# Kernel tuning notes

Measured on AMD Instinct MI355X. Metric: run time of the kernel, lower is better.

## Reference

```python
"""Four-layer hybrid post-norm decoder trunk (interleaved token mixers, macaron SwiGLU, DeepNorm).

Layer i uses token mixer (i mod 3): 0 = DSA sparse attention with a lightweight token indexer
and gathered top-k keys, 1 = FoX forgetting attention, 2 = DeepSeek-V3-style multi-head latent
attention. Every layer is: half-step SwiGLU FFN -> token mixer -> half-step SwiGLU FFN, each
sub-layer wrapped as x <- LayerNorm(ALPHA * x + sublayer(x)).

Inputs : x (BATCH, SEQ, D_MODEL) float32 plus the learned parameters built in setup_inputs().
Output : (BATCH, SEQ, D_MODEL) float32.
"""
import jax, jax.numpy as jnp
from jax import lax

D_MODEL = 1024
BATCH = 8
SEQ = 4096
DEPTH = 4

N_MIXERS = 3
HEAD_DIM = 64
N_HEADS = D_MODEL // HEAD_DIM
MIX_WIDTH = N_HEADS * HEAD_DIM
ROT_DIM = HEAD_DIM // 4
ROPE_THETA = 500000.0
Q_BLOCK = 128
IDX_HEADS = 8
IDX_DIM = 64
IDX_ROT = IDX_DIM // 4
TOPK_MAX = 256
DSA_BLOCK = 32
FOX_HEADS = N_HEADS
MLA_HEADS = N_HEADS
MLA_NOPE = 64
MLA_ROPE = 32
MLA_V = 64
Q_LORA = 384
KV_LORA = 256
D_FF = 2816
ALPHA = (2.0 * DEPTH) ** 0.25
BETA = (8.0 * DEPTH) ** -0.25
LN_EPS = 1e-5
RMS_EPS = 1e-6
N_DSA = (DEPTH + 2) // 3
N_FOX = (DEPTH + 1) // 3
N_MLA = DEPTH // 3
DSA_IN = 3 * MIX_WIDTH + IDX_HEADS * IDX_DIM + IDX_DIM + IDX_HEADS
FOX_IN = 3 * MIX_WIDTH + FOX_HEADS
MLA_IN = Q_LORA + KV_LORA + MLA_ROPE


def layer_norm(x, g, b):
    xf = x.astype(jnp.float32)
    mu = jnp.mean(xf, axis=-1, keepdims=True)
    var = jnp.mean(jnp.square(xf - mu), axis=-1, keepdims=True)
    return ((xf - mu) * lax.rsqrt(var + LN_EPS) * g.astype(jnp.float32) + b.astype(jnp.float32)).astype(x.dtype)


def rms_norm(x, g):
    xf = x.astype(jnp.float32)
    ms = jnp.mean(jnp.square(xf), axis=-1, keepdims=True)
    return (xf * lax.rsqrt(ms + RMS_EPS) * g.astype(jnp.float32)).astype(x.dtype)


def rope_tables(seq_len, dim):
    inv = ROPE_THETA ** (-jnp.arange(0, dim, 2, dtype=jnp.float32) / dim)
    ang = jnp.arange(seq_len, dtype=jnp.float32)[:, None] * inv[None, :]
    return jnp.cos(ang), jnp.sin(ang)


def apply_rope(x, cos, sin):
    half = x.shape[-1] // 2
    x1, x2 = x[..., :half], x[..., half:]
    c = cos[None, :, None, :].astype(x.dtype)
    s = sin[None, :, None, :].astype(x.dtype)
    return jnp.concatenate([x1 * c - x2 * s, x1 * s + x2 * c], axis=-1)


def partial_rope(x, cos, sin, rot):
    return jnp.concatenate([apply_rope(x[..., :rot], cos, sin), x[..., rot:]], axis=-1)


def swiglu(x, w13, w2):
    gate, up = jnp.split(x @ w13, 2, axis=-1)
    return (jax.nn.silu(gate) * up) @ w2


def causal_block_attention(q, k, v, scale, cum=None):
    """Causal softmax attention swept over 128-query blocks against the visible key prefix.
    q, k: (B, S, H, dk); v: (B, S, H, dv); cum: optional (B, H, S) cumulative log-forget."""
    S = q.shape[1]
    outs = []
    for i in range(S // Q_BLOCK):
        lo, hi = i * Q_BLOCK, (i + 1) * Q_BLOCK
        s = jnp.einsum('bqhd,bkhd->bhqk', q[:, lo:hi], k[:, :hi]).astype(jnp.float32) * scale
        if cum is not None:
            s = s + cum[:, :, lo:hi, None] - cum[:, :, None, :hi]
        mask = jnp.arange(lo, hi)[:, None] >= jnp.arange(hi)[None, :]
        p = jax.nn.softmax(jnp.where(mask, s, -jnp.inf), axis=-1).astype(v.dtype)
        outs.append(jnp.einsum('bhqk,bkhd->bqhd', p, v[:, :hi]))
    return jnp.concatenate(outs, axis=1)


def dsa_mixer(x, w_in, w_out, cos_p, sin_p):
    """DSA: indexer I[t,s] = sum_h w[t,h] relu(q_idx[t,h].k_idx[s]); keep top-k causal keys,
    gather them and run multi-head softmax attention (partial rotary) over the gathered set."""
    B, S, _ = x.shape
    d = MIX_WIDTH
    di = IDX_HEADS * IDX_DIM
    q, k, v, qi, ki, wi = jnp.split(x @ w_in, [d, 2 * d, 3 * d, 3 * d + di, 3 * d + di + IDX_DIM], axis=-1)
    q = partial_rope(q.reshape(B, S, N_HEADS, HEAD_DIM), cos_p, sin_p, ROT_DIM)
    k = partial_rope(k.reshape(B, S, N_HEADS, HEAD_DIM), cos_p, sin_p, ROT_DIM)
    v = v.reshape(B, S, N_HEADS, HEAD_DIM)
    qi = partial_rope(qi.reshape(B, S, IDX_HEADS, IDX_DIM), cos_p, sin_p, IDX_ROT)
    ki = partial_rope(ki.reshape(B, S, 1, IDX_DIM), cos_p, sin_p, IDX_ROT)[:, :, 0]
    wi = wi.astype(jnp.float32) * (IDX_HEADS ** -0.5)
    topk = min(TOPK_MAX, S // 4)
    scale = HEAD_DIM ** -0.5
    key_pos = jnp.arange(S)

    def block(i):
        lo = i * DSA_BLOCK
        t = lo + jnp.arange(DSA_BLOCK)
        qb = lax.dynamic_slice_in_dim(q, lo, DSA_BLOCK, axis=1)
        qib = lax.dynamic_slice_in_dim(qi, lo, DSA_BLOCK, axis=1)
        wib = lax.dynamic_slice_in_dim(wi, lo, DSA_BLOCK, axis=1)
        dots = jnp.einsum('bqhd,bkd->bqhk', qib, ki).astype(jnp.float32) * (IDX_DIM ** -0.5)
        idx_score = jnp.einsum('bqh,bqhk->bqk', wib, jax.nn.relu(dots))
        idx_score = jnp.where(t[:, None] >= key_pos[None, :], idx_score, -jnp.inf)
        _, sel = lax.top_k(idx_score, topk)
        ks = jax.vmap(lambda kk, ii: kk[ii])(k, sel)
        vs = jax.vmap(lambda vv, ii: vv[ii])(v, sel)
        logits = jnp.einsum('bqhd,bqkhd->bhqk', qb, ks).astype(jnp.float32) * scale
        valid = sel <= t[None, :, None]
        p = jax.nn.softmax(jnp.where(valid[:, None], logits, -jnp.inf), axis=-1).astype(v.dtype)
        return jnp.einsum('bhqk,bqkhd->bqhd', p, vs)

    out = lax.map(block, jnp.arange(S // DSA_BLOCK))
    out = jnp.transpose(out, (1, 0, 2, 3, 4)).reshape(B, S, d)
    return out @ w_out


def fox_mixer(x, w_in, b_f, w_out):
    """FoX forgetting attention: per-head forget gates f_j = sigmoid(w_f.x_j + b_f), logits carry
    the cumulative log-forget bias; no rotary in these heads."""
    B, S, _ = x.shape
    d = MIX_WIDTH
    q, k, v, f = jnp.split(x @ w_in, [d, 2 * d, 3 * d], axis=-1)
    q = q.reshape(B, S, FOX_HEADS, HEAD_DIM)
    k = k.reshape(B, S, FOX_HEADS, HEAD_DIM)
    v = v.reshape(B, S, FOX_HEADS, HEAD_DIM)
    log_f = jax.nn.log_sigmoid(f.astype(jnp.float32) + b_f.astype(jnp.float32))
    cum = jnp.transpose(jnp.cumsum(log_f, axis=1), (0, 2, 1))
    o = causal_block_attention(q, k, v, HEAD_DIM ** -0.5, cum)
    return o.reshape(B, S, d) @ w_out


def mla_mixer(x, w_dqkv, q_norm_g, w_uq, kv_norm_g, w_ukv, w_out, cos_m, sin_m):
    """Multi-head latent attention: low-rank q and kv latents (RMS-normed), per-head up-projection,
    decoupled rotary query parts and a single shared rotary key."""
    B, S, _ = x.shape
    cq, ckv, k_rope = jnp.split(x @ w_dqkv, [Q_LORA, Q_LORA + KV_LORA], axis=-1)
    q = (rms_norm(cq, q_norm_g) @ w_uq).reshape(B, S, MLA_HEADS, MLA_NOPE + MLA_ROPE)
    q_nope, q_rope = q[..., :MLA_NOPE], apply_rope(q[..., MLA_NOPE:], cos_m, sin_m)
    kv = (rms_norm(ckv, kv_norm_g) @ w_ukv).reshape(B, S, MLA_HEADS, MLA_NOPE + MLA_V)
    k_nope, v = kv[..., :MLA_NOPE], kv[..., MLA_NOPE:]
    k_rope = apply_rope(k_rope[:, :, None, :], cos_m, sin_m)
    q = jnp.concatenate([q_nope, q_rope], axis=-1)
    k = jnp.concatenate([k_nope, jnp.broadcast_to(k_rope, (B, S, MLA_HEADS, MLA_ROPE))], axis=-1)
    o = causal_block_attention(q, k, v, (MLA_NOPE + MLA_ROPE) ** -0.5)
    return o.reshape(B, S, MLA_HEADS * MLA_V) @ w_out


def setup_inputs(seed: int = 0) -> dict:
    key = jax.random.key(seed)
    ks = jax.random.split(key, 20)
    nrm = lambda k, shape, fan_in, s=1.0: jax.random.normal(k, shape, jnp.float32) * (fan_in ** -0.5) * s
    x = jax.random.normal(ks[0], (BATCH, SEQ, D_MODEL), jnp.float32)
    ffn1_w13 = nrm(ks[1], (DEPTH, D_MODEL, 2 * D_FF), D_MODEL)
    ffn1_w2 = nrm(ks[2], (DEPTH, D_FF, D_MODEL), D_FF, BETA)
    ffn2_w13 = nrm(ks[3], (DEPTH, D_MODEL, 2 * D_FF), D_MODEL)
    ffn2_w2 = nrm(ks[4], (DEPTH, D_FF, D_MODEL), D_FF, BETA)
    ln_g = 1.0 + 0.02 * jax.random.normal(ks[5], (DEPTH, 3, D_MODEL), jnp.float32)
    ln_b = 0.02 * jax.random.normal(ks[6], (DEPTH, 3, D_MODEL), jnp.float32)
    w_out = nrm(ks[7], (DEPTH, MIX_WIDTH, D_MODEL), MIX_WIDTH, BETA)
    dsa_w_in = nrm(ks[8], (N_DSA, D_MODEL, DSA_IN), D_MODEL)
    fox_w_in = nrm(ks[9], (N_FOX, D_MODEL, FOX_IN), D_MODEL)
    fox_b_f = (jnp.broadcast_to(jnp.linspace(1.0, 6.0, FOX_HEADS, dtype=jnp.float32), (N_FOX, FOX_HEADS))
               + 0.1 * jax.random.normal(ks[10], (N_FOX, FOX_HEADS), jnp.float32))
    mla_w_dqkv = nrm(ks[11], (N_MLA, D_MODEL, MLA_IN), D_MODEL)
    mla_q_norm_g = 1.0 + 0.02 * jax.random.normal(ks[12], (N_MLA, Q_LORA), jnp.float32)
    mla_w_uq = nrm(ks[13], (N_MLA, Q_LORA, MLA_HEADS * (MLA_NOPE + MLA_ROPE)), Q_LORA)
    mla_kv_norm_g = 1.0 + 0.02 * jax.random.normal(ks[14], (N_MLA, KV_LORA), jnp.float32)
    mla_w_ukv = nrm(ks[15], (N_MLA, KV_LORA, MLA_HEADS * (MLA_NOPE + MLA_V)), KV_LORA)
    return {"x": x, "ffn1_w13": ffn1_w13, "ffn1_w2": ffn1_w2, "ffn2_w13": ffn2_w13, "ffn2_w2": ffn2_w2,
            "ln_g": ln_g, "ln_b": ln_b, "w_out": w_out, "dsa_w_in": dsa_w_in, "fox_w_in": fox_w_in,
            "fox_b_f": fox_b_f, "mla_w_dqkv": mla_w_dqkv, "mla_q_norm_g": mla_q_norm_g,
            "mla_w_uq": mla_w_uq, "mla_kv_norm_g": mla_kv_norm_g, "mla_w_ukv": mla_w_ukv}


def reference(x, ffn1_w13, ffn1_w2, ffn2_w13, ffn2_w2, ln_g, ln_b, w_out, dsa_w_in, fox_w_in,
              fox_b_f, mla_w_dqkv, mla_q_norm_g, mla_w_uq, mla_kv_norm_g, mla_w_ukv):
    S = x.shape[1]
    cos_p, sin_p = rope_tables(S, ROT_DIM)
    cos_m, sin_m = rope_tables(S, MLA_ROPE)
    for i in range(DEPTH):
        x = layer_norm(ALPHA * x + 0.5 * swiglu(x, ffn1_w13[i], ffn1_w2[i]), ln_g[i, 0], ln_b[i, 0])
        kind, j = i % N_MIXERS, i // N_MIXERS
        if kind == 0:
            y = dsa_mixer(x, dsa_w_in[j], w_out[i], cos_p, sin_p)
        elif kind == 1:
            y = fox_mixer(x, fox_w_in[j], fox_b_f[j], w_out[i])
        else:
            y = mla_mixer(x, mla_w_dqkv[j], mla_q_norm_g[j], mla_w_uq[j], mla_kv_norm_g[j],
                          mla_w_ukv[j], w_out[i], cos_m, sin_m)
        x = layer_norm(ALPHA * x + y, ln_g[i, 1], ln_b[i, 1])
        x = layer_norm(ALPHA * x + 0.5 * swiglu(x, ffn2_w13[i], ffn2_w2[i]), ln_g[i, 2], ln_b[i, 2])
    return x
```

## Files before the change

kernel.hip:

```cpp
#include <hip/hip_runtime.h>
#include <hip/hip_cooperative_groups.h>
#include <cstdio>
#include <cstdint>
namespace cg = cooperative_groups;
#ifndef MK_MULTI
#define MK_MULTI 0
#endif
typedef __bf16 bf2_t __attribute__((ext_vector_type(2)));
typedef float f32x2_t __attribute__((ext_vector_type(2)));
__device__ __forceinline__ unsigned pk_bf16(float lo, float hi) { f32x2_t v = {lo, hi}; return __builtin_bit_cast(unsigned, __builtin_convertvector(v, bf2_t)); }
__device__ __forceinline__ float bf_lo(unsigned w) { return __uint_as_float(w << 16); }
__device__ __forceinline__ float bf_hi(unsigned w) { return __uint_as_float(w & 0xffff0000u); }
#define LOG2E 1.4426950408889634f
namespace pg8 {
#define PG8_LAS __attribute__((address_space(3)))
typedef unsigned short bf16_t;
typedef short bf16x8 __attribute__((ext_vector_type(8)));
typedef float f32x4 __attribute__((ext_vector_type(4)));
typedef unsigned u32x4 __attribute__((ext_vector_type(4)));
constexpr int BM = 256, BK = 64, HALF = 128, HTB = HALF * BK * 2  , STAGE_BYTES = 8 * HTB, NXCD = 8, WGM = 8;

__host__ __device__ __forceinline__ int lds_byte(int r, int c) { const int st = (r >> 4) * 2 + (c >> 5), rr = r & 15, cc = c & 31, ob = rr * 64 + cc * 2; return st * 1024 + (ob ^ (((ob >> 9) & 1) << 5)); }
__host__ __device__ __forceinline__ void stage_rc(int b, int& R, int& C) { const int st = b / 1024, sb = b % 1024, swz = sb ^ (((sb >> 9) & 1) << 5); R = (st >> 1) * 16 + swz / 64; C = (st & 1) * 32 + (swz % 64) / 2; }
__host__ __device__ __forceinline__ int perm32(int rho) { const int n = rho >> 4, i = rho & 15; return 8 * (i >> 2) + 4 * n + (i & 3); }
// ... 314 lines not shown
        else if (j < 20) { const int L = j - 16; W = p.in[7] + (size_t)L * 1024 * 1024; Nsrc = 1024; Npad = 1024; WT = (bf16_t*)(ws + WS_W + (size_t)L * W_LSTRIDE + WOUT_OFF); }
        else if (j < 22) { W = p.in[8] + (size_t)(j - 20) * 1024 * 3656; Nsrc = 3656; Npad = 3840; mode = 2; WT = (bf16_t*)(ws + WS_WDSA + (size_t)(j - 20) * WDSA_STRIDE); }
        else if (j == 22) { W = p.in[9]; Nsrc = 3088; Npad = 3328; WT = (bf16_t*)(ws + WS_WFOX); }
        else if (j == 23) { W = p.in[11]; Nsrc = 672; Npad = 768; WT = (bf16_t*)(ws + WS_WDQKV); }
        else if (j == 24) { W = p.in[13]; K = 384; Nsrc = 1536; Npad = 1536; mode = 4; gain = p.in[12]; WT = (bf16_t*)(ws + WS_WUQ); }
        else { W = p.in[15]; K = 256; Nsrc = 2048; Npad = 2048; mode = 5; gain = p.in[14]; WT = (bf16_t*)(ws + WS_WUKV); }
        const int nblk = Npad / 32, nitems = (K / 64) * nblk;
        for (int it = gw; it < nitems; it += NGW) transpose_item(W, K, Nsrc, WT, mode, gain, scr, it, nblk, lane);
    }
    { const f32x4* x4 = (const f32x4*)p.in[0]; f32x4* o4 = (f32x4*)p.out; u32x2* xb = (u32x2*)(ws + WS_XB);
      const int nth = G * 512;
      for (int i = bid * 512 + tid; i < M_TOK * DM / 4; i += nth) { const f32x4 v = x4[i]; o4[i] = v; u32x2 w; w.x = pk_bf16(v[0], v[1]); w.y = pk_bf16(v[2], v[3]); xb[i] = w; } }
    { float* csp = (float*)(ws + WS_CSP); float* csm = (float*)(ws + WS_CSM); const int nth = G * 512;
      for (int i = bid * 512 + tid; i < 32768 + 65536; i += nth) {
          int t, d; float inv; float* dst;
          if (i < 32768) { t = i >> 3; d = i & 7; inv = powf(500000.0f, -(float)d * 0.125f); dst = csp + (size_t)i * 2; }
          else { const int i2 = i - 32768; t = i2 >> 4; d = i2 & 15; inv = powf(500000.0f, -(float)d * 0.0625f); dst = csm + (size_t)i2 * 2; }
          const float ang = (float)t * inv; dst[0] = cosf(ang); dst[1] = sinf(ang); } }
}

__device__ __forceinline__ void ln_phase(float* X, bf16_t* XB, const float* g, const float* b, int G, int bid) {
    const int tid = opaque_tid(), lane = tid & 63, wid = __builtin_amdgcn_readfirstlane(tid >> 6);
    const int gw = bid * 8 + wid, NGW = G * 8;
    f32x4 gv[4], bv[4];
#pragma unroll
    for (int j = 0; j < 4; ++j) { gv[j] = ((const f32x4*)g)[lane + 64 * j]; bv[j] = ((const f32x4*)b)[lane + 64 * j]; }
    for (int row = gw; row < M_TOK; row += NGW) {
        f32x4* xr = (f32x4*)(X + (size_t)row * DM) + lane;
        f32x4 v[4]; float s = 0.f;
#pragma unroll
        for (int j = 0; j < 4; ++j) { v[j] = xr[64 * j]; s += (v[j][0] + v[j][1]) + (v[j][2] + v[j][3]); }
        const float mean = wave_sum(s) * (1.f / DM); float s2 = 0.f;
#pragma unroll
        for (int j = 0; j < 4; ++j) { v[j] = v[j] - mean; s2 += (v[j][0] * v[j][0] + v[j][1] * v[j][1]) + (v[j][2] * v[j][2] + v[j][3] * v[j][3]); }
        const float rstd = 1.f / sqrtf(wave_sum(s2) * (1.f / DM) + 1e-5f);
        u32x2* o8 = (u32x2*)(XB + (size_t)row * DM) + lane;
#pragma unroll
        for (int j = 0; j < 4; ++j) { const f32x4 y = v[j] * rstd * gv[j] + bv[j]; xr[64 * j] = y; u32x2 w; w.x = pk_bf16(y[0], y[1]); w.y = pk_bf16(y[2], y[3]); o8[64 * j] = w; }
    }
}

__device__ __forceinline__ void fox_scan_phase(LAS unsigned char* lds, const float* LF, float* CUM, int G, int bid) {
    const int tid = opaque_tid(), lane = tid & 63, wid = tid >> 6;
    LAS float* wt = (LAS float*)lds;
    for (int seq = bid; seq < 128; seq += G) {
        const int b = seq >> 4, h = seq & 15;
        float v[8]; float run = 0.f;
#pragma unroll
        for (int e = 0; e < 8; ++e) { run += LF[((size_t)b * SEQ + tid * 8 + e) * 16 + h]; v[e] = run; }
        float x = run;
#pragma unroll
        for (int o = 1; o < 64; o <<= 1) { const float y = __shfl_up(x, o); if (lane >= o) x += y; }
        if (lane == 63) wt[wid] = x;
        __syncthreads();
        float off = x - run;
        for (int w = 0; w < wid; ++w) off += wt[w];
        float* dst = CUM + (size_t)seq * SEQ + tid * 8;
        f32x4 o0 = {v[0] + off, v[1] + off, v[2] + off, v[3] + off}, o1 = {v[4] + off, v[5] + off, v[6] + off, v[7] + off};
        *(f32x4*)dst = o0; *(f32x4*)(dst + 4) = o1;
        __syncthreads();
    }
}

__device__ __forceinline__ void mla_norm_phase(const bf16_t* C, bf16_t* CQN, bf16_t* CKVN, bf16_t* KR, const float* csm, int G, int bid) {
    const int tid = opaque_tid(), lane = tid & 63, wid = __builtin_amdgcn_readfirstlane(tid >> 6);
    const int gw = bid * 8 + wid, NGW = G * 8;
    for (int row = gw; row < M_TOK; row += NGW) {
        const bf16_t* c = C + (size_t)row * 768;
        float q[8]; float s1 = 0.f;
        if (lane < 48) { const u32x4 r = *(const u32x4*)(c + lane * 8);
            q[0] = bf_lo(r.x); q[1] = bf_hi(r.x); q[2] = bf_lo(r.y); q[3] = bf_hi(r.y); q[4] = bf_lo(r.z); q[5] = bf_hi(r.z); q[6] = bf_lo(r.w); q[7] = bf_hi(r.w);
#pragma unroll
            for (int e = 0; e < 8; ++e) s1 += q[e] * q[e]; }
        else {
#pragma unroll
            for (int e = 0; e < 8; ++e) q[e] = 0.f; }
        const float rq = 1.0f / sqrtf(wave_sum(s1) * (1.f / 384.f) + 1e-6f);
        const u32x2 r2 = *(const u32x2*)(c + 384 + lane * 4);
        float k0 = bf_lo(r2.x), k1 = bf_hi(r2.x), k2 = bf_lo(r2.y), k3 = bf_hi(r2.y);
        const float rk = 1.0f / sqrtf(wave_sum(k0 * k0 + k1 * k1 + k2 * k2 + k3 * k3) * (1.f / 256.f) + 1e-6f);
        if (lane < 48) { u32x4 w; w.x = pk_bf16(q[0] * rq, q[1] * rq); w.y = pk_bf16(q[2] * rq, q[3] * rq); w.z = pk_bf16(q[4] * rq, q[5] * rq); w.w = pk_bf16(q[6] * rq, q[7] * rq);
            *(u32x4*)(CQN + (size_t)row * 384 + lane * 8) = w; }
        { u32x2 w; w.x = pk_bf16(k0 * rk, k1 * rk); w.y = pk_bf16(k2 * rk, k3 * rk); *(u32x2*)(CKVN + (size_t)row * 256 + lane * 4) = w; }
        if (lane < 16) { const int t = row & 4095; const float x1 = __uint_as_float((unsigned)c[640 + lane] << 16), x2 = __uint_as_float((unsigned)c[656 + lane] << 16);
            const float cs = csm[((size_t)t * 16 + lane) * 2], sn = csm[((size_t)t * 16 + lane) * 2 + 1];
            *(unsigned*)(KR + (size_t)row * 32 + 2 * lane) = pk_bf16(x1 * cs - x2 * sn, x1 * sn + x2 * cs); }
    }
}

#define MFMA32(a, b, c) __builtin_amdgcn_mfma_f32_32x32x16_bf16((a), (b), (c), 0, 0, 0)
template <int NV>
__device__ __forceinline__ void dsa_select(const LAS unsigned* row, int nch, int lane, unsigned long long* mrow) {
    unsigned v[NV];
#pragma unroll
    for (int c = 0; c < NV; ++c) v[c] = (c < nch) ? row[64 * c + lane] : 0u;
    unsigned T = 0u; bool exact = false;
    for (int bit = 31; bit >= 0; --bit) {
        const unsigned cand = T | (1u << bit); int cnt = 0;
#pragma unroll
        for (int c = 0; c < NV; ++c) { cnt += __popcll(__ballot(v[c] >= cand)); asm volatile("" : "+s"(cnt)); }
        if (cnt >= 256) { T = cand; if (cnt == 256) { exact = true; break; } }
    }
    int r = 1 << 30;
    if (!exact) { int ngt = 0;
#pragma unroll
        for (int c = 0; c < NV; ++c) { ngt += __popcll(__ballot(v[c] > T)); asm volatile("" : "+s"(ngt)); }
        r = 256 - ngt; }
    unsigned long long myword = 0ull;
#pragma unroll
    for (int c = 0; c < NV; ++c) {
        const unsigned long long gt = __ballot(v[c] > T); unsigned long long eq = __ballot(v[c] == T);
        const int pe = __popcll(eq); const int take = pe < r ? pe : (r > 0 ? r : 0);
        for (int drop = pe - take; drop > 0; --drop) eq &= ~(1ull << (63 - __clzll(eq)));
        r -= take; const unsigned long long word = gt | eq;
        if (lane == c) myword = word;
        asm volatile("" : "+s"(r), "+v"(myword));
    }
    mrow[lane] = myword;
}
__device__ __forceinline__ void dsa_index_phase(LAS unsigned char* lds, const bf16_t* QI, const bf16_t* KI, const float* WI, unsigned long long* MASK, int G, int bid) {
    LAS unsigned* sc = (LAS unsigned*)lds;
    const int tid = opaque_tid(), lane = tid & 63, wid = __builtin_amdgcn_readfirstlane(tid >> 6), lq = lane & 31, hi = lane >> 5;
    for (int u = bid; u < 4096; u += G) {
        const int b = u >> 9, t0 = (u & 511) * 8; const size_t rowbase = (size_t)b * SEQ;
        if (t0 < 256) {
            const int t = t0 + wid, nb = t + 1 - 64 * lane;
            const unsigned long long word = nb >= 64 ? ~0ull : (nb <= 0 ? 0ull : ((1ull << nb) - 1ull));
            MASK[(rowbase + t) * 64 + lane] = word;
            continue;
        }
        const int nch = (t0 + 8 + 63) >> 6, ntile = 2 * nch;
        bf16x8 qa[2][4];
#pragma unroll
        for (int mt = 0; mt < 2; ++mt)
#pragma unroll
            for (int s = 0; s < 4; ++s) qa[mt][s] = *(const bf16x8*)(QI + (rowbase + t0 + 4 * mt + (lq >> 3)) * 512 + (lq & 7) * 64 + 16 * s + 8 * hi);
        f32x4 w4[8];
#pragma unroll
        for (int tl = 0; tl < 8; ++tl) w4[tl] = *(const f32x4*)(WI + (rowbase + t0 + tl) * 8 + 4 * hi);
        bf16x8 kn[4];
        const bf16_t* kbase = KI + (rowbase + lq) * 64 + 8 * hi;
#pragma unroll
        for (int s = 0; s < 4; ++s) kn[s] = *(const bf16x8*)(kbase + (size_t)wid * 32 * 64 + 16 * s);
        for (int tile = wid; tile < ntile; tile += 8) {
            const int key0 = tile * 32;
            bf16x8 kb[4];
#pragma unroll
            for (int s = 0; s < 4; ++s) kb[s] = kn[s];
            if (tile + 8 < ntile) {
#pragma unroll
                for (int s = 0; s < 4; ++s) kn[s] = *(const bf16x8*)(kbase + (size_t)(tile + 8) * 32 * 64 + 16 * s);
            }
            f32x16 c0, c1;
#pragma unroll
            for (int i = 0; i < 16; ++i) { c0[i] = 0.f; c1[i] = 0.f; }
#pragma unroll
            for (int s = 0; s < 4; ++s) { c0 = MFMA32(qa[0][s], kb[s], c0); c1 = MFMA32(qa[1][s], kb[s], c1); }
            float part[8];
#pragma unroll
            for (int g = 0; g < 4; ++g) {
                part[g] = (w4[g][0] * fmaxf(c0[4 * g], 0.f) + w4[g][1] * fmaxf(c0[4 * g + 1], 0.f)) + (w4[g][2] * fmaxf(c0[4 * g + 2], 0.f) + w4[g][3] * fmaxf(c0[4 * g + 3], 0.f));
                part[4 + g] = (w4[4 + g][0] * fmaxf(c1[4 * g], 0.f) + w4[4 + g][1] * fmaxf(c1[4 * g + 1], 0.f)) + (w4[4 + g][2] * fmaxf(c1[4 * g + 2], 0.f) + w4[4 + g][3] * fmaxf(c1[4 * g + 3], 0.f));
            }
#pragma unroll
            for (int tl = 0; tl < 8; ++tl) part[tl] += __shfl_xor(part[tl], 32);
            const int key = key0 + lq;
#pragma unroll
            for (int k = 0; k < 4; ++k) {
                const int tl = 4 * hi + k; const unsigned hm_ = (unsigned)(-hi); float f = __uint_as_float((__float_as_uint(part[k]) & ~hm_) | (__float_as_uint(part[4 + k]) & hm_));
                f = (f == 0.f) ? 0.f : f;
                const unsigned bits = __float_as_uint(f); unsigned uu = (bits & 0x80000000u) ? ~bits : (bits | 0x80000000u);
                if (key > t0 + tl) uu = 0u;
                sc[tl * 4096 + key] = uu;
            }
        }
        __syncthreads();
        {
            const LAS unsigned* row = sc + wid * 4096; unsigned long long* mrow = MASK + (rowbase + t0 + wid) * 64;
            if (nch <= 32) dsa_select<32>(row, nch, lane, mrow); else dsa_select<64>(row, nch, lane, mrow);
        }
        __syncthreads();
    }
}

struct AttnArgs { const bf16_t* Q; const bf16_t* K; const bf16_t* V; bf16_t* O; const bf16_t* QR; const bf16_t* KR; const float* CUM; const unsigned long long* MASK; };
template <int MODE>
__device__ __forceinline__ void attn_phase(LAS unsigned char* lds, const AttnArgs a, int G, int bid) {
    constexpr int DQK = (MODE == 2) ? 96 : 64, NKS = DQK / 16, KROW = (DQK + 8) * 2, VROW = 144;
    constexpr int KBUF = 64 * KROW, VBUF = 64 * VROW, OFF_K = 0, OFF_V = 2 * KBUF, OFF_C = OFF_V + 2 * VBUF;
    const int tid = opaque_tid(), lane = tid & 63, wid = __builtin_amdgcn_readfirstlane(tid >> 6), lq = lane & 31, hi = lane >> 5;
    const int qq = (lane & 15) >> 2, pp = lane & 3, blk = (lane >> 4) & 1;
    const float NEG = -__builtin_inff();
    for (int ui = bid; ui < 2048; ui += G) {
        const int w = ui & 255, j = ui >> 8, xcd = w & 7, ii = w >> 3, bh = xcd + 8 * (ii >> 1), half = ii & 1, jj = j >> 1;
        const int qb = half == 0 ? ((j & 1) ? 12 - 4 * jj : 15 - 4 * jj) : ((j & 1) ? 13 - 4 * jj : 14 - 4 * jj);
        const int b = bh >> 4, h = bh & 15; const size_t rowbase = (size_t)b * SEQ;
        const int q0 = qb * 256 + wid * 32, qg = q0 + lq, nkt = 4 * qb + 4, ktd = q0 >> 6;
        bf16x8 qf[NKS];
#pragma unroll
        for (int s = 0; s < 4; ++s) qf[s] = *(const bf16x8*)(a.Q + (rowbase + qg) * 1024 + h * 64 + 16 * s + 8 * hi);
        if constexpr (MODE == 2) {
#pragma unroll
            for (int s = 4; s < 6; ++s) qf[s] = *(const bf16x8*)(a.QR + (rowbase + qg) * 512 + h * 32 + 16 * (s - 4) + 8 * hi);
        }
        f32x16 o0, o1;
#pragma unroll
        for (int i = 0; i < 16; ++i) { o0[i] = 0.f; o1[i] = 0.f; }
        float m_run = -1e30f, l_run = 0.f;
        u32x4 rk, rv, rk2 = {0u, 0u, 0u, 0u}; float rc = 0.f;
        unsigned long long mw_cur = 0ull, mw_next = 0ull;
        const int lrow = tid >> 3, lcc = tid & 7;
#define ATT_LOADG(kt_) do { const size_t gr_ = rowbase + 64 * (kt_) + lrow; \
            rk = *(const u32x4*)(a.K + gr_ * 1024 + h * 64 + lcc * 8); rv = *(const u32x4*)(a.V + gr_ * 1024 + h * 64 + lcc * 8); \
            if constexpr (MODE == 2) { if (tid < 256) rk2 = *(const u32x4*)(a.KR + (rowbase + 64 * (kt_) + (tid >> 2)) * 32 + (tid & 3) * 8); } \
            if constexpr (MODE == 1) { if (tid < 64) rc = a.CUM[(size_t)bh * SEQ + 64 * (kt_) + tid]; } } while (0)
#define ATT_STORE(buf_) do { *(LAS u32x4*)(lds + OFF_K + (buf_) * KBUF + lrow * KROW + lcc * 16) = rk; *(LAS u32x4*)(lds + OFF_V + (buf_) * VBUF + lrow * VROW + lcc * 16) = rv; \
            if constexpr (MODE == 2) { if (tid < 256) *(LAS u32x4*)(lds + OFF_K + (buf_) * KBUF + (tid >> 2) * KROW + 128 + (tid & 3) * 16) = rk2; } \
            if constexpr (MODE == 1) { if (tid < 64) *(LAS float*)(lds + OFF_C + (buf_) * 256 + tid * 4) = rc; } } while (0)
        ATT_LOADG(0); ATT_STORE(0);
        if constexpr (MODE == 0) mw_cur = a.MASK[(rowbase + qg) * 64];
        __syncthreads();
        for (int kt = 0; kt < nkt; ++kt) {
            const int buf = kt & 1;
            if (kt + 1 < nkt) ATT_LOADG(kt + 1);
            if constexpr (MODE == 0) { if (kt + 1 <= ktd) mw_next = a.MASK[(rowbase + qg) * 64 + kt + 1]; }
            if (kt <= ktd) {
                const LAS unsigned char* kbp = lds + OFF_K + buf * KBUF; const LAS unsigned char* vbp = lds + OFF_V + buf * VBUF;
                f32x16 s0, s1;
#pragma unroll
                for (int i = 0; i < 16; ++i) { s0[i] = 0.f; s1[i] = 0.f; }
#pragma unroll
                for (int s = 0; s < NKS; ++s) {
                    const bf16x8 a0 = *(const LAS bf16x8*)(kbp + lq * KROW + (16 * s + 8 * hi) * 2);
                    const bf16x8 a1 = *(const LAS bf16x8*)(kbp + (32 + lq) * KROW + (16 * s + 8 * hi) * 2);
                    s0 = MFMA32(a0, qf[s], s0); s1 = MFMA32(a1, qf[s], s1);
                }
                if constexpr (MODE == 1) {
                    const LAS unsigned char* cb = lds + OFF_C + buf * 256;
#pragma unroll
                    for (int g = 0; g < 4; ++g) { const f32x4 ca = *(const LAS f32x4*)(cb + (8 * g + 4 * hi) * 4), cc = *(const LAS f32x4*)(cb + (32 + 8 * g + 4 * hi) * 4);
#pragma unroll
                        for (int e = 0; e < 4; ++e) { s0[4 * g + e] -= ca[e]; s1[4 * g + e] -= cc[e]; } }
                }
                if constexpr (MODE == 0) {
                    const unsigned wl = (unsigned)mw_cur >> (4 * hi), wh = (unsigned)(mw_cur >> 32) >> (4 * hi);
#pragma unroll
                    for (int i = 0; i < 16; ++i) { const int pos = (i & 3) + 8 * (i >> 2); if (!((wl >> pos) & 1u)) s0[i] = NEG; if (!((wh >> pos) & 1u)) s1[i] = NEG; }
                } else {
                    if (kt == ktd) {
                        const int kbase = 64 * kt + 4 * hi;
#pragma unroll
                        for (int i = 0; i < 16; ++i) { const int kl = (i & 3) + 8 * (i >> 2); if (kbase + kl > qg) s0[i] = NEG; if (kbase + 32 + kl > qg) s1[i] = NEG; }
                    }
                }
                float mx = fmaxf(s0[0], s1[0]);
#pragma unroll
                for (int i = 1; i < 16; ++i) mx = fmaxf(mx, fmaxf(s0[i], s1[i]));
                mx = fmaxf(mx, __shfl_xor(mx, 32));
                const float mn = fmaxf(m_run, mx), alpha = __builtin_amdgcn_exp2f(m_run - mn);
                m_run = mn;
                float ls = 0.f;
#pragma unroll
                for (int i = 0; i < 16; ++i) { s0[i] = __builtin_amdgcn_exp2f(s0[i] - mn); s1[i] = __builtin_amdgcn_exp2f(s1[i] - mn); ls += s0[i] + s1[i]; }
                l_run = l_run * alpha + ls;
#pragma unroll
                for (int i = 0; i < 16; ++i) { o0[i] *= alpha; o1[i] *= alpha; }
                bf16x8 pf[4];
#pragma unroll
                for (int s = 0; s < 2; ++s) {
                    u32x4 t0, t1;
                    t0.x = pk_bf16(s0[8 * s], s0[8 * s + 1]); t0.y = pk_bf16(s0[8 * s + 2], s0[8 * s + 3]); t0.z = pk_bf16(s0[8 * s + 4], s0[8 * s + 5]); t0.w = pk_bf16(s0[8 * s + 6], s0[8 * s + 7]);
                    t1.x = pk_bf16(s1[8 * s], s1[8 * s + 1]); t1.y = pk_bf16(s1[8 * s + 2], s1[8 * s + 3]); t1.z = pk_bf16(s1[8 * s + 4], s1[8 * s + 5]); t1.w = pk_bf16(s1[8 * s + 6], s1[8 * s + 7]);
                    pf[s] = __builtin_bit_cast(bf16x8, t0); pf[2 + s] = __builtin_bit_cast(bf16x8, t1);
                }
#pragma unroll
                for (int ks = 0; ks < 4; ++ks) {
#pragma unroll
                    for (int dh = 0; dh < 2; ++dh) {
                        const LAS unsigned char* ap = vbp + (16 * ks + 4 * hi + qq) * VROW + (32 * dh + 16 * blk + 4 * pp) * 2;
                        const s16x4 lo4 = __builtin_amdgcn_ds_read_tr16_b64_v4i16((LAS s16x4*)ap);
                        const s16x4 hi4 = __builtin_amdgcn_ds_read_tr16_b64_v4i16((LAS s16x4*)(ap + 8 * VROW));
                        const bf16x8 av = __builtin_shufflevector(lo4, hi4, 0, 1, 2, 3, 4, 5, 6, 7);
                        if (dh == 0) o0 = MFMA32(av, pf[ks], o0); else o1 = MFMA32(av, pf[ks], o1);
                    }
                }
            }
            if (kt + 1 < nkt) ATT_STORE(buf ^ 1);
            __syncthreads();
            mw_cur = mw_next;
        }
        const float lt = l_run + __shfl_xor(l_run, 32), inv = 1.0f / lt;
        bf16_t* op = a.O + (rowbase + qg) * 1024 + h * 64 + 4 * hi;
#pragma unroll
        for (int g = 0; g < 4; ++g) {
            u32x2 w0, w1;
            w0.x = pk_bf16(o0[4 * g] * inv, o0[4 * g + 1] * inv); w0.y = pk_bf16(o0[4 * g + 2] * inv, o0[4 * g + 3] * inv);
            w1.x = pk_bf16(o1[4 * g] * inv, o1[4 * g + 1] * inv); w1.y = pk_bf16(o1[4 * g + 2] * inv, o1[4 * g + 3] * inv);
            *(u32x2*)(op + 8 * g) = w0; *(u32x2*)(op + 32 + 8 * g) = w1;
        }
#undef ATT_LOADG
#undef ATT_STORE
    }
}
#ifndef REP_ATTN
#define REP_ATTN 1
#endif
#ifndef REP_IDX
#define REP_IDX 1
#endif
#ifndef REP_G13
#define REP_G13 1
#endif
__global__ void __launch_bounds__(512, 2) mega(Params p) {
    extern __shared__ __attribute__((aligned(16))) unsigned char lds_raw[];
    LAS unsigned char* lds = (LAS unsigned char*)lds_raw;
    cg::grid_group grid = cg::this_grid();
    const int G = gridDim.x, bid = blockIdx.x;
    unsigned char* ws = p.ws;
    int ph = 0; const int lo = p.ph_lo, hi = p.ph_hi;
#define RUN() (ph >= lo && ph < hi)
#define SEAM() do { if (ph >= lo && ph + 1 < hi) grid.sync(); ++ph; } while (0)
    bf16_t* XB = (bf16_t*)(ws + WS_XB);
    bf16_t* HB = (bf16_t*)(ws + WS_BIG);
    bf16_t* QO = (bf16_t*)(ws + WS_BIG); bf16_t* KB = (bf16_t*)(ws + WS_BIG + 64 * MiB); bf16_t* VB = (bf16_t*)(ws + WS_BIG + 128 * MiB);
    const float* csp = (const float*)(ws + WS_CSP); const float* csm = (const float*)(ws + WS_CSM);
    bf16_t* QI = (bf16_t*)(ws + WS_EXT); bf16_t* KI = (bf16_t*)(ws + WS_EXT + 32 * MiB); float* WI = (float*)(ws + WS_EXT + 36 * MiB); unsigned long long* MASK = (unsigned long long*)(ws + WS_EXT + 37 * MiB);
    float* LF = (float*)(ws + WS_EXT); float* CUM = (float*)(ws + WS_EXT + 2 * MiB);
    bf16_t* CQN = (bf16_t*)(ws + WS_EXT); bf16_t* CKVN = (bf16_t*)(ws + WS_EXT + 24 * MiB); bf16_t* KR = (bf16_t*)(ws + WS_EXT + 40 * MiB); bf16_t* QR = (bf16_t*)(ws + WS_EXT + 42 * MiB);
    bf16_t* CB = (bf16_t*)(ws + WS_BIG);

    if (RUN()) prologue_phase(lds, p, G, bid);
    SEAM();
    for (int L = 0; L < 4; ++L) {
        const int kind = L % 3, jm = L / 3;
        unsigned char* lw = ws + WS_W + (size_t)L * W_LSTRIDE;
        for (int sub = 0; sub < 3; ++sub) {
            if (sub != 1) {
                if (RUN()) {
                    pg8::Gemm g{XB, (const bf16_t*)(lw + (sub == 0 ? W13_OFF0 : W13_OFF1)), M_TOK, 5632, 1024};
                    pg8::StaticOrder S; S.init(M_TOK, 5632, G, bid);
                    pg8::EpiSwiglu E{HB};
                    for (int rep = 0; rep < REP_G13; ++rep) pg8::gemm_phase<pg8::EpiSwiglu, pg8::StaticOrder, true, true>(lds, g, S, E);
                }
                SEAM();
            } else {
                if (RUN()) {
                    pg8::EpiProj E{}; E.QO = QO; E.KB = KB; E.VB = VB; E.csp = csp; E.csm = csm; E.wscale = 0.35355339059327373f * 0.125f;
                    const bf16_t* Bt; int N;
                    if (kind == 0) { E.mode = 1; E.X0 = QI; E.KI = KI; E.F0 = WI; E.qscale = 0.125f * LOG2E; Bt = (const bf16_t*)(ws + WS_WDSA + (size_t)jm * WDSA_STRIDE); N = 3840; }
                    else if (kind == 1) { E.mode = 2; E.F0 = LF; E.bfox = p.in[10]; E.qscale = 0.125f * LOG2E; Bt = (const bf16_t*)(ws + WS_WFOX); N = 3328; }
                    else { E.mode = 3; E.X0 = CB; E.qscale = 1.f; Bt = (const bf16_t*)(ws + WS_WDQKV); N = 768; }
                    pg8::Gemm g{XB, Bt, M_TOK, N, 1024};
                    pg8::StaticOrder S; S.init(M_TOK, N, G, bid);
                    pg8::gemm_phase<pg8::EpiProj, pg8::StaticOrder, true, true>(lds, g, S, E);
                }
                SEAM();
                if (kind == 0) {
                    if (RUN()) for (int rep = 0; rep < REP_IDX; ++rep) dsa_index_phase(lds, QI, KI, WI, MASK, G, bid);
                    SEAM();
                    if (RUN()) { AttnArgs a{QO, KB, VB, XB, nullptr, nullptr, nullptr, MASK}; for (int rep = 0; rep < REP_ATTN; ++rep) attn_phase<0>(lds, a, G, bid); }
                    SEAM();
                } else if (kind == 1) {
                    if (RUN()) fox_scan_phase(lds, LF, CUM, G, bid);
                    SEAM();
                    if (RUN()) { AttnArgs a{QO, KB, VB, XB, nullptr, nullptr, CUM, nullptr}; for (int rep = 0; rep < REP_ATTN; ++rep) attn_phase<1>(lds, a, G, bid); }
                    SEAM();
                } else {
                    if (RUN()) mla_norm_phase(CB, CQN, CKVN, KR, csm, G, bid);
                    SEAM();
                    if (RUN()) {
                        for (int gi = 0; gi < 2; ++gi) {
                            pg8::EpiProj E{}; E.QO = QO; E.KB = KB; E.VB = VB; E.csp = csp; E.csm = csm; E.X0 = QR; E.mode = 4 + gi; E.qscale = 0.10206207261596575f * LOG2E;
                            const int N = gi == 0 ? 1536 : 2048, K = gi == 0 ? 384 : 256;
                            pg8::Gemm g{gi == 0 ? CQN : CKVN, (const bf16_t*)(ws + (gi == 0 ? WS_WUQ : WS_WUKV)), M_TOK, N, K};
                            pg8::StaticOrder S; S.init(M_TOK, N, G, bid);
                            pg8::gemm_phase<pg8::EpiProj, pg8::StaticOrder, true, true>(lds, g, S, E);
                        }
                    }
                    SEAM();
                    if (RUN()) { AttnArgs a{QO, KB, VB, XB, QR, KR, nullptr, nullptr}; for (int rep = 0; rep < REP_ATTN; ++rep) attn_phase<2>(lds, a, G, bid); }
                    SEAM();
                }
            }
            if (RUN()) {
                const bf16_t* A = sub != 1 ? HB : XB; const int K = sub != 1 ? FFD : 1024;
                const bf16_t* Bt = (const bf16_t*)(lw + (sub == 0 ? W2_OFF0 : (sub == 2 ? W2_OFF1 : WOUT_OFF)));
                pg8::Gemm g{A, Bt, M_TOK, 1024, K};
                pg8::StaticOrder S; S.init(M_TOK, 1024, G, bid);
                pg8::EpiResid E{p.out, ALPHA_DN, sub != 1 ? 0.5f : 1.0f};
                pg8::gemm_phase<pg8::EpiResid, pg8::StaticOrder, true, true>(lds, g, S, E);
            }
            SEAM();
            if (RUN()) ln_phase(p.out, XB, p.in[5] + (size_t)(L * 3 + sub) * 1024, p.in[6] + (size_t)(L * 3 + sub) * 1024, G, bid);
            SEAM();
        }
    }
}
constexpr int N_PHASES = 46;

extern "C" void kernel_launch(void* const* d_in, const int* in_sizes, int n_in, void* d_out, int out_size, void* d_ws, size_t ws_size, hipStream_t stream) {
    static int grid = 0;
    if (grid == 0) {
        int dev = 0, cus = 0, per_cu = 0;
        hipGetDevice(&dev);
        hipDeviceGetAttribute(&cus, hipDeviceAttributeMultiprocessorCount, dev);
        if (hipFuncSetAttribute((const void*)mega, hipFuncAttributeMaxDynamicSharedMemorySize, LDS_BYTES) != hipSuccess) fprintf(stderr, "kernel_launch: hipFuncSetAttribute failed\n");
        if (hipOccupancyMaxActiveBlocksPerMultiprocessor(&per_cu, (const void*)mega, 512, LDS_BYTES) != hipSuccess || per_cu < 1) { fprintf(stderr, "kernel_launch: occupancy query says %d\n", per_cu); per_cu = 1; }
        (void)hipGetLastError();
        grid = cus * 1;
        if (ws_size < 498 * MiB) fprintf(stderr, "kernel_launch: workspace too small: %zu\n", ws_size);
        if (n_in != 16) fprintf(stderr, "kernel_launch: expected 16 inputs, got %d\n", n_in);
    }
    Params p{};
    for (int i = 0; i < 16; ++i) p.in[i] = (const float*)d_in[i];
    p.out = (float*)d_out; p.ws = (unsigned char*)d_ws;
#if MK_MULTI
    for (int ph = 0; ph < N_PHASES; ++ph) { p.ph_lo = ph; p.ph_hi = ph + 1; hipLaunchKernelGGL(mega, dim3(grid), dim3(512), LDS_BYTES, stream, p); }
#else
    p.ph_lo = 0; p.ph_hi = 1 << 20;
    void* args[] = {&p};
    hipError_t e = hipLaunchCooperativeKernel((const void*)mega, dim3(grid), dim3(512), args, LDS_BYTES, stream);
    if (e != hipSuccess) fprintf(stderr, "cooperative launch failed: %s (grid %d)\n", hipGetErrorString(e), grid);
#endif
}
```

Baseline: 11.02 ms.

## Replace cooperative grid.sync with hierarchical per-XCD atomic barrier

```diff
diff --git a/kernel.hip b/kernel.hip
--- a/kernel.hip
+++ b/kernel.hip
@@ -640,6 +640,79 @@
 #undef ATT_STORE
     }
 }
+#define XB_TMO      128
+#define XB_XCNT(j)  (256  + 64 * (j))
+#define XB_XSUB(j)  (1280 + 64 * (j))
+#define XB_XGEN(j)  (2304 + 64 * (j))
+#define XB_TOP      3328
+#define XB_TOPGEN   3392
+#define XCD_BAR_WORDS 3456
+#define XB_SPIN_CAP (1u << 18)
+
+__device__ __forceinline__ unsigned xb_ld(unsigned* p)              { return __hip_atomic_load(p, __ATOMIC_RELAXED, __HIP_MEMORY_SCOPE_AGENT); }
+__device__ __forceinline__ unsigned xb_add(unsigned* p, unsigned v) { return __hip_atomic_fetch_add(p, v, __ATOMIC_RELAXED, __HIP_MEMORY_SCOPE_AGENT); }
+__device__ __forceinline__ unsigned xb_xcc_id() { return (unsigned)__builtin_amdgcn_s_getreg((3 << 11) | 20) & 0xFu; }
+#define XB_SPIN(cond, bar) do { unsigned _sp = 0; while (cond) { __builtin_amdgcn_s_sleep(1); \
+    if ((++_sp & 255u) == 0u) { if (xb_ld(&(bar)[XB_TMO])) break; if (_sp > XB_SPIN_CAP) { atomicAdd(&(bar)[XB_TMO], 1u); break; } } } } while (0)
+
+struct XcdBarrier {
+    unsigned* bar; unsigned x;
+    volatile LAS unsigned* st;
+};
+
+__device__ __forceinline__ XcdBarrier xcd_barrier_post(unsigned* bar, volatile LAS unsigned* st) {
+    XcdBarrier b; b.bar = bar; b.x = xb_xcc_id(); b.st = st;
+    if (threadIdx.x == 0) (void)xb_add(&bar[XB_XCNT(b.x)], 1u);
+    return b;
+}
+__device__ __forceinline__ void xcd_barrier_complete(unsigned* bar, unsigned x, unsigned& nloc, unsigned& nx) {
+    const unsigned G = gridDim.x * gridDim.y * gridDim.z;
+    unsigned sum, cnt, mine, sp = 0u;
+    for (;;) {
+        sum = 0u; cnt = 0u; mine = 0u;
+#pragma unroll
+        for (unsigned j = 0; j < 16; ++j) { const unsigned c = xb_ld(&bar[XB_XCNT(j)]); sum += c; cnt += (c > 0u) ? 1u : 0u; mine = (j == x) ? c : mine; }
+        if (sum == G) break;
+        __builtin_amdgcn_s_sleep(1);
+        if ((++sp & 255u) == 0u) { if (xb_ld(&bar[XB_TMO])) break; if (sp > XB_SPIN_CAP) { atomicAdd(&bar[XB_TMO], 1u); break; } }
+    }
+    nloc = mine > 0u ? mine : 1u; nx = cnt > 0u ? cnt : 1u;
+}
+
+__device__ __forceinline__ void xcd_barrier(const XcdBarrier& b) {
+    asm volatile("s_waitcnt vmcnt(0)" ::: "memory");
+    __syncthreads();
+    if (threadIdx.x == 0) {
+        unsigned* bar = b.bar;
+        __builtin_amdgcn_s_waitcnt(0);
+        unsigned nloc = b.st[0], nx = b.st[1];
+        if (nloc == 0u) { xcd_barrier_complete(bar, b.x, nloc, nx); b.st[0] = nloc; b.st[1] = nx; }
+        const unsigned old = xb_add(&bar[XB_XSUB(b.x)], 1u);
+        const unsigned gen = old / nloc;
+        if (old + 1u == (gen + 1u) * nloc) {
+            __builtin_amdgcn_fence(__ATOMIC_RELEASE, "agent");
+            asm volatile("s_waitcnt vmcnt(0)" ::: "memory");
+            const unsigned og = xb_add(&bar[XB_TOP], 1u);
+            const unsigned tg = og / nx;
+            if (og + 1u == (tg + 1u) * nx) xb_add(&bar[XB_TOPGEN], 1u);
+            else XB_SPIN(xb_ld(&bar[XB_TOPGEN]) == tg, bar);
+            __builtin_amdgcn_fence(__ATOMIC_ACQUIRE, "agent");
+            xb_add(&bar[XB_XGEN(b.x)], 1u);
+            asm volatile("s_waitcnt vmcnt(0)" ::: "memory");
+        } else {
+            XB_SPIN(xb_ld(&bar[XB_XGEN(b.x)]) == gen, bar);
+            __builtin_amdgcn_fence(__ATOMIC_ACQUIRE, "agent");
+            asm volatile("s_waitcnt vmcnt(0)" ::: "memory");
+        }
+    }
+    __syncthreads();
+}
+#ifndef REP_SYNC
+#define REP_SYNC 1
+#endif
+#ifndef REP_PRO
+#define REP_PRO 1
+#endif
 #ifndef REP_ATTN
 #define REP_ATTN 1
 #endif
@@ -656,8 +729,12 @@
     const int G = gridDim.x, bid = blockIdx.x;
     unsigned char* ws = p.ws;
     int ph = 0; const int lo = p.ph_lo, hi = p.ph_hi;
+    volatile LAS unsigned* bst = (volatile LAS unsigned*)(lds + 131072 + 64);
+    if (threadIdx.x < 2) bst[threadIdx.x] = 0u;
+    __syncthreads();
+    XcdBarrier xbar = xcd_barrier_post((unsigned*)(ws + 0), bst);
 #define RUN() (ph >= lo && ph < hi)
-#define SEAM() do { if (ph >= lo && ph + 1 < hi) grid.sync(); ++ph; } while (0)
+#define SEAM() do { if (ph >= lo && ph + 1 < hi) { for (int rs_ = 0; rs_ < REP_SYNC; ++rs_) { if (ph == 0) grid.sync(); else xcd_barrier(xbar); } } ++ph; } while (0)
     bf16_t* XB = (bf16_t*)(ws + WS_XB);
     bf16_t* HB = (bf16_t*)(ws + WS_BIG);
     bf16_t* QO = (bf16_t*)(ws + WS_BIG); bf16_t* KB = (bf16_t*)(ws + WS_BIG + 64 * MiB); bf16_t* VB = (bf16_t*)(ws + WS_BIG + 128 * MiB);
@@ -667,7 +744,7 @@
     bf16_t* CQN = (bf16_t*)(ws + WS_EXT); bf16_t* CKVN = (bf16_t*)(ws + WS_EXT + 24 * MiB); bf16_t* KR = (bf16_t*)(ws + WS_EXT + 40 * MiB); bf16_t* QR = (bf16_t*)(ws + WS_EXT + 42 * MiB);
     bf16_t* CB = (bf16_t*)(ws + WS_BIG);
 
-    if (RUN()) prologue_phase(lds, p, G, bid);
+    if (RUN()) for (int rep = 0; rep < REP_PRO; ++rep) prologue_phase(lds, p, G, bid);
     SEAM();
     for (int L = 0; L < 4; ++L) {
         const int kind = L % 3, jm = L / 3;
@@ -749,6 +826,7 @@
         if (ws_size < 498 * MiB) fprintf(stderr, "kernel_launch: workspace too small: %zu\n", ws_size);
         if (n_in != 16) fprintf(stderr, "kernel_launch: expected 16 inputs, got %d\n", n_in);
     }
+    (void)hipMemsetAsync(d_ws, 0, 65536, stream);
     Params p{};
     for (int i = 0; i < 16; ++i) p.in[i] = (const float*)d_in[i];
     p.out = (float*)d_out; p.ws = (unsigned char*)d_ws;
```

Result: faster. 10.37 ms (-5.9%).
